# Optimization experiments

Hardware: AMD Instinct MI355X
Metric: run time of the kernel (lower is better)

Reference implementation:

```python
import math
import jax
import jax.numpy as jnp
from jax import lax

D_MODEL = 1024
BATCH = 16
SEQ = 4096
DEPTH = 4

GRID_W = 64
CTX_LEN = 256
EPS = 1e-6
D_FF = 2816
FFN_RES_W = 0.5
N_MOD = 9
HY_W = 256
SSD_HEADS = 8
SSD_HEAD_DIM = 64
SSD_W = SSD_HEADS * SSD_HEAD_DIM
SSD_GROUPS = 2
SSD_STATE = 128
SSD_CHUNK = 64
SC_W = 256
D_MIX = HY_W + SSD_W + SC_W
SHORT_K = 3
HY_ORDER = 2
HY_EMB = 33
HY_FH = 64
HY_FOUT = HY_ORDER * 2 * HY_W
HY_FAST = 0.3
HY_SLOW = 1.5
HY_TARGET = 1e-2
HY_IN = 3 * HY_W
SSD_XBC = SSD_W + 2 * SSD_GROUPS * SSD_STATE
SC_IN = 3 * SC_W
IN_SPLITS = (HY_IN, HY_IN + SSD_W, HY_IN + SSD_W + SSD_XBC, HY_IN + SSD_W + SSD_XBC + 2 * SSD_HEADS)
D_IN = IN_SPLITS[-1] + SC_IN


def rmsnorm(x, g):
    xf = x.astype(jnp.float32)
    y = xf * lax.rsqrt(jnp.mean(xf * xf, axis=-1, keepdims=True) + EPS)
    return (y * g.astype(jnp.float32)).astype(x.dtype)


def sub_in(x, g_pre, mod, i):
    return rmsnorm(x, g_pre) * (1.0 + mod[:, :, 3 * i + 1]) + mod[:, :, 3 * i]


def sub_out(x, y, g_post, mod, i, res_w):
    return x + res_w * mod[:, :, 3 * i + 2] * rmsnorm(y, g_post)


def swiglu(h, w_in, w_out):
    g, u = jnp.split(h @ w_in, 2, axis=-1)
    return (jax.nn.silu(g) * u) @ w_out


def dwconv(u, w, b, n_seg):
    bsz, L, C = u.shape
    K = w.shape[0]
    p = K // 2
    seg = L // n_seg
    up = jnp.pad(u.reshape(bsz, n_seg, seg, C), ((0, 0), (0, 0), (p, p), (0, 0)))
    y = up[:, :, 0:seg] * w[0]
    for j in range(1, K):
        y = y + up[:, :, j:j + seg] * w[j]
    if b is not None:
        y = y + b
    return y.reshape(bsz, L, C)


def hyena_filters(L, fw1, fb1, fw2, fb2, fw3, fb3, fw4, freq):
    f32 = jnp.float32
    t = jnp.linspace(0.0, 1.0, L, dtype=f32)[:, None]
    bands = (HY_EMB - 1) // 2
    w = 2.0 * math.pi * jnp.arange(L, dtype=f32)[:, None] / L
    f = jnp.linspace(1e-4, bands - 1, bands, dtype=f32)[None, :]
    z = jnp.concatenate([t, jnp.cos(f * w), -jnp.sin(f * w)], axis=-1)
    fr = freq.astype(f32)
    h = jnp.sin(fr * (z @ fw1.astype(f32) + fb1.astype(f32)))
    h = jnp.sin(fr * (h @ fw2.astype(f32) + fb2.astype(f32)))
    h = jnp.sin(fr * (h @ fw3.astype(f32) + fb3.astype(f32)))
    h = h @ fw4.astype(f32)
    deltas = jnp.linspace(math.log(HY_TARGET) / HY_SLOW, math.log(HY_TARGET) / HY_FAST, HY_W, dtype=f32)
    decay = jnp.exp(-t * jnp.abs(deltas))
    h = h.reshape(L, HY_ORDER, 2, HY_W) * decay[:, None, None, :]
    k = jnp.concatenate([h[:, :, 0], jnp.zeros((1, HY_ORDER, HY_W), f32), h[:0:-1, :, 1]], axis=0)
    return jnp.fft.rfft(k, axis=0)


def hyena_long_conv(u, kf, bias):
    L = u.shape[1]
    v, x1, x2 = jnp.split(u.astype(jnp.float32), 3, axis=-1)
    bias = bias.astype(jnp.float32)
    z = v
    for o, gate in enumerate((x1, x2)):
        zf = jnp.fft.rfft(z, n=2 * L, axis=1)
        z = gate * (jnp.fft.irfft(zf * kf[:, o], n=2 * L, axis=1)[:, :L] + bias[o] * z)
    return z


def ssd_scan(xdt, dA, Bm, Cm, h0, want_y):
    b, l, nh, p = xdt.shape
    g = Bm.shape[2]
    r = nh // g
    n = Bm.shape[-1]
    q = SSD_CHUNK
    c = l // q
    X = xdt.reshape(b, c, q, g, r, p)
    A = dA.reshape(b, c, q, g, r)
    Bc = Bm.reshape(b, c, q, g, n)
    Cc = Cm.reshape(b, c, q, g, n)
    Acs = jnp.cumsum(A, axis=2)
    A_tot = Acs[:, :, -1]
    decay_to_end = jnp.exp(A_tot[:, :, None] - Acs)
    chunk_states = jnp.einsum('bcqgn,bcqgr,bcqgrp->bcgrpn', Bc, decay_to_end, X)

    def step(h_prev, inp):
        s, a = inp
        return jnp.exp(a)[..., None, None] * h_prev + s, h_prev

    h_final, h_starts = lax.scan(step, h0, (jnp.moveaxis(chunk_states, 1, 0), jnp.moveaxis(A_tot, 1, 0)))
    if not want_y:
        return h_final
    h_starts = jnp.moveaxis(h_starts, 0, 1)
    seg = Acs[:, :, :, None] - Acs[:, :, None, :]
    mask = jnp.tril(jnp.ones((q, q), dtype=bool))[:, :, None, None]
    Lmat = jnp.exp(jnp.where(mask, seg, -jnp.inf))
    scores = jnp.einsum('bclgn,bcsgn->bclsg', Cc, Bc)
    y_diag = jnp.einsum('bclsg,bclsgr,bcsgrp->bclgrp', scores, Lmat, X)
    y_off = jnp.einsum('bclgn,bcgrpn,bclgr->bclgrp', Cc, h_starts, jnp.exp(Acs))
    return (y_diag + y_off).reshape(b, l, nh, p), h_final


def token_mixers(p, n_seg, kf, h0_f, h0_b, want_out, hy_conv_w, hy_conv_b, hy_bias, ssd_conv_w, ssd_conv_b,
                 ssd_a_log, ssd_dt_bias, ssd_d, sc_conv_w, mix_gain):
    f32 = jnp.float32
    bsz, L, _ = p.shape
    hy, z, xbc, dt_raw, scp = jnp.split(p, IN_SPLITS, axis=-1)
    xbc = jax.nn.silu(dwconv(xbc, ssd_conv_w, ssd_conv_b, n_seg)).astype(f32)
    xs, Bm, Cm = jnp.split(xbc, [SSD_W, SSD_W + SSD_GROUPS * SSD_STATE], axis=-1)
    xs = xs.reshape(bsz, L, SSD_HEADS, SSD_HEAD_DIM)
    Bm = Bm.reshape(bsz, L, SSD_GROUPS, SSD_STATE)
    Cm = Cm.reshape(bsz, L, SSD_GROUPS, SSD_STATE)
    dt = jax.nn.softplus(dt_raw.astype(f32).reshape(bsz, L, 2, SSD_HEADS) + ssd_dt_bias.astype(f32))
    a = -jnp.exp(ssd_a_log.astype(f32))
    dt_f = dt[:, :, 0]
    res_f = ssd_scan(xs * dt_f[..., None], dt_f * a[0], Bm, Cm, h0_f, want_out)
    rev = lambda t: jnp.flip(t, axis=1)
    dt_b = rev(dt[:, :, 1])
    res_b = ssd_scan(rev(xs) * dt_b[..., None], dt_b * a[1], rev(Bm), rev(Cm), h0_b, want_out)
    if not want_out:
        return None, res_f, res_b
    (y_f, h_f), (y_b, h_b) = res_f, res_b
    y = y_f + rev(y_b) + ssd_d.astype(f32)[:, None] * xs
    y_ssd = rmsnorm(y.reshape(bsz, L, SSD_W) * jax.nn.silu(z.astype(f32)), mix_gain[HY_W:HY_W + SSD_W])
    y_hy = rmsnorm(hyena_long_conv(dwconv(hy, hy_conv_w, hy_conv_b, n_seg), kf, hy_bias), mix_gain[:HY_W])
    gb, gc, hx = jnp.split(scp, 3, axis=-1)
    y_sc = rmsnorm(gb * dwconv(gc * hx, sc_conv_w, None, n_seg), mix_gain[HY_W + SSD_W:])
    out = jnp.concatenate([y_hy.astype(p.dtype), y_ssd.astype(p.dtype), y_sc], axis=-1)
    return out, h_f, h_b


def setup_inputs(seed: int = 0) -> dict:
    key = jax.random.key(seed)
    ks = iter(jax.random.split(key, 40))
    f32 = jnp.float32
    nrm = lambda shape, scale: scale * jax.random.normal(next(ks), shape, f32)
    gain = lambda shape: 1.0 + 0.02 * jax.random.normal(next(ks), shape, f32)
    x = nrm((BATCH, SEQ, D_MODEL), 1.0)
    c = nrm((BATCH, D_MODEL), 1.0)
    ctx = nrm((BATCH, CTX_LEN, D_MODEL), 1.0)
    c_ctx = nrm((D_MODEL,), 1.0)
    w_mod = nrm((DEPTH, D_MODEL, N_MOD * D_MODEL), 0.5 * D_MODEL ** -0.5)
    b_mod = nrm((DEPTH, N_MOD * D_MODEL), 0.02)
    norm_g = gain((DEPTH, 6, D_MODEL))
    ffn_w_in = nrm((DEPTH, 2, D_MODEL, 2 * D_FF), D_MODEL ** -0.5)
    ffn_w_out = nrm((DEPTH, 2, D_FF, D_MODEL), D_FF ** -0.5)
    w_in = nrm((DEPTH, D_MODEL, D_IN), D_MODEL ** -0.5)
    w_out = nrm((DEPTH, D_MIX, D_MODEL), D_MIX ** -0.5)
    hy_conv_w = nrm((DEPTH, SHORT_K, HY_IN), SHORT_K ** -0.5)
    hy_conv_b = nrm((DEPTH, HY_IN), 0.02)
    hy_fw1 = nrm((DEPTH, HY_EMB, HY_FH), HY_EMB ** -0.5)
    hy_fb1 = nrm((DEPTH, HY_FH), 0.02)
    hy_fw2 = nrm((DEPTH, HY_FH, HY_FH), HY_FH ** -0.5)
    hy_fb2 = nrm((DEPTH, HY_FH), 0.02)
    hy_fw3 = nrm((DEPTH, HY_FH, HY_FH), HY_FH ** -0.5)
    hy_fb3 = nrm((DEPTH, HY_FH), 0.02)
    hy_fw4 = nrm((DEPTH, HY_FH, HY_FOUT), HY_FH ** -0.5)
    hy_freq = gain((DEPTH, HY_FH))
    hy_bias = nrm((DEPTH, HY_ORDER, HY_W), 1.0)
    ssd_conv_w = nrm((DEPTH, SHORT_K, SSD_XBC), SHORT_K ** -0.5)
    ssd_conv_b = nrm((DEPTH, SSD_XBC), 0.02)
    ssd_a_log = jnp.log(jax.random.uniform(next(ks), (DEPTH, 2, SSD_HEADS), f32, minval=1.0, maxval=16.0))
    u = jax.random.uniform(next(ks), (DEPTH, 2, SSD_HEADS), f32)
    dt0 = jnp.exp(u * (math.log(0.1) - math.log(1e-3)) + math.log(1e-3))
    ssd_dt_bias = dt0 + jnp.log(-jnp.expm1(-dt0))
    ssd_d = gain((DEPTH, SSD_HEADS))
    sc_conv_w = nrm((DEPTH, SHORT_K, SC_W), SHORT_K ** -0.5)
    mix_gain = gain((DEPTH, D_MIX))
    return {'x': x, 'c': c, 'ctx': ctx, 'c_ctx': c_ctx, 'w_mod': w_mod, 'b_mod': b_mod, 'norm_g': norm_g,
            'ffn_w_in': ffn_w_in, 'ffn_w_out': ffn_w_out, 'w_in': w_in, 'w_out': w_out,
            'hy_conv_w': hy_conv_w, 'hy_conv_b': hy_conv_b, 'hy_fw1': hy_fw1, 'hy_fb1': hy_fb1,
            'hy_fw2': hy_fw2, 'hy_fb2': hy_fb2, 'hy_fw3': hy_fw3, 'hy_fb3': hy_fb3, 'hy_fw4': hy_fw4,
            'hy_freq': hy_freq, 'hy_bias': hy_bias, 'ssd_conv_w': ssd_conv_w, 'ssd_conv_b': ssd_conv_b,
            'ssd_a_log': ssd_a_log, 'ssd_dt_bias': ssd_dt_bias, 'ssd_d': ssd_d, 'sc_conv_w': sc_conv_w,
            'mix_gain': mix_gain}


def reference(x, c, ctx, c_ctx, w_mod, b_mod, norm_g, ffn_w_in, ffn_w_out, w_in, w_out, hy_conv_w, hy_conv_b,
              hy_fw1, hy_fb1, hy_fw2, hy_fb2, hy_fw3, hy_fb3, hy_fw4, hy_freq, hy_bias, ssd_conv_w, ssd_conv_b,
              ssd_a_log, ssd_dt_bias, ssd_d, sc_conv_w, mix_gain):
    bsz, n_lat, _ = x.shape
    rows = n_lat // GRID_W
    cbsz, ctx_len, _ = ctx.shape
    silu_c = jax.nn.silu(c)
    silu_cc = jax.nn.silu(c_ctx)
    xc = ctx
    h_zero = jnp.zeros((cbsz, SSD_GROUPS, SSD_HEADS // SSD_GROUPS, SSD_HEAD_DIM, SSD_STATE), jnp.float32)
    for l in range(DEPTH):
        last = l == DEPTH - 1
        mod_x = (silu_c @ w_mod[l] + b_mod[l]).reshape(bsz, 1, N_MOD, D_MODEL)
        mod_c = (silu_cc @ w_mod[l] + b_mod[l]).reshape(1, 1, N_MOD, D_MODEL)
        g = norm_g[l]
        mp = (hy_conv_w[l], hy_conv_b[l], hy_bias[l], ssd_conv_w[l], ssd_conv_b[l], ssd_a_log[l],
              ssd_dt_bias[l], ssd_d[l], sc_conv_w[l], mix_gain[l])
        fp = (hy_fw1[l], hy_fb1[l], hy_fw2[l], hy_fb2[l], hy_fw3[l], hy_fb3[l], hy_fw4[l], hy_freq[l])
# ... rest of the reference not shown
```

## Files before the change

kernel.hip:

```cpp
#include <hip/hip_runtime.h>
#include <hip/hip_cooperative_groups.h>
#include <cstdio>
#include <cstring>
namespace cg = cooperative_groups;

typedef unsigned short bf16_t;
typedef short bf16x8 __attribute__((ext_vector_type(8)));
typedef float f32x4 __attribute__((ext_vector_type(4)));
typedef unsigned u32x4 __attribute__((ext_vector_type(4)));
typedef unsigned u32x2 __attribute__((ext_vector_type(2)));
__device__ __forceinline__ u32x4 mk4(unsigned a, unsigned b, unsigned c, unsigned d) { return (u32x4){a, b, c, d}; }
__device__ __forceinline__ u32x4 zero_u4() { unsigned z = 0u; asm volatile("" : "+v"(z)); return (u32x4){z, z, z, z}; }
__device__ __forceinline__ u32x2 mk2(unsigned a, unsigned b) { return (u32x2){a, b}; }

constexpr int NB = 16, SEQ = 4096, DM = 1024, DEPTH = 4, LC = 256;
constexpr int TL = NB * SEQ, TC = NB * LC, TA = TL + TC;
constexpr int DFF = 2816, DIN = 3088;
constexpr int MODROW = 9 * DM;
constexpr int MODLAYER = 17 * MODROW;
constexpr int HALF_LDS = 71680;
constexpr int LDS_BYTES = 2 * HALF_LDS;
constexpr int LDS_TOTAL = LDS_BYTES + 16;
constexpr float EPS = 1e-6f;

// ... 393 lines not shown
    float v;
    if (k == 0) v = (float)i * inv_lm1;
    else {
      const int j = (k - 1) & 15;
      const double f = 1e-4 + (double)j * ((15.0 - 1e-4) / 15.0);
      double r = f * (double)i * inv_l;
      r -= floor(r);
      const float ang = 6.283185307179586f * (float)r;
      v = (k <= 16) ? cosf(ang) : -sinf(ang);
    }
    sF[idx] = v;
  }
  __syncthreads();
  const int u = tid & 63, pg = tid >> 6;
  const float fr = p.freq[l * 64 + u];
  {
    const float* W = p.fw1 + (size_t)l * 33 * 64; const float bb = p.fb1[l * 64 + u];
#pragma unroll 1
    for (int q = 0; q < 4; ++q) {
      const int ps = pg * 4 + q; float a = bb;
      for (int k = 0; k < 33; ++k) a += sF[ps * 33 + k] * W[k * 64 + u];
      sH1[ps * 64 + u] = sinf(fr * a);
    }
  }
  __syncthreads();
  {
    const float* W = p.fw2 + (size_t)l * 64 * 64; const float bb = p.fb2[l * 64 + u];
#pragma unroll 1
    for (int q = 0; q < 4; ++q) {
      const int ps = pg * 4 + q; float a = bb;
      for (int k = 0; k < 64; ++k) a += sH1[ps * 64 + k] * W[k * 64 + u];
      sH2[ps * 64 + u] = sinf(fr * a);
    }
  }
  __syncthreads();
  {
    const float* W = p.fw3 + (size_t)l * 64 * 64; const float bb = p.fb3[l * 64 + u];
#pragma unroll 1
    for (int q = 0; q < 4; ++q) {
      const int ps = pg * 4 + q; float a = bb;
      for (int k = 0; k < 64; ++k) a += sH2[ps * 64 + k] * W[k * 64 + u];
      sH3[ps * 64 + u] = sinf(fr * a);
    }
  }
  __syncthreads();
  const float* W4 = p.fw4 + (size_t)l * 64 * 1024;
  const float a0 = -3.0701134573253944f, a1 = -15.350567286626972f;
  for (int cc = 0; cc < 4; ++cc) {
    const int col = tid + 256 * cc;
    const int o = col >> 9, dr = (col >> 8) & 1, ch = col & 255;
    const float dl = fabsf(a0 + (float)ch * ((a1 - a0) / 255.f));
    for (int half = 0; half < 2; ++half) {
      float acc[8];
#pragma unroll
      for (int q = 0; q < 8; ++q) acc[q] = 0.f;
      for (int k = 0; k < 64; ++k) {
        const float wv = W4[k * 1024 + col];
#pragma unroll
        for (int q = 0; q < 8; ++q) acc[q] += sH3[(half * 8 + q) * 64 + k] * wv;
      }
#pragma unroll
      for (int q = 0; q < 8; ++q) {
        const int i = pos0 + half * 8 + q;
        const float t = (float)i * inv_lm1;
        const float v = acc[q] * expf(-t * dl);
        float* kb = (L == SEQ) ? p.kfl + (size_t)(o * 256 + ch) * 8192 : p.kfc + (size_t)(o * 256 + ch) * 512;
        const int mid = (L == SEQ) ? 4096 : 256;
        const int idx = (dr == 0) ? mid + i : ((i >= 1) ? mid - i : 0);
        kb[idx] = v;
      }
    }
  }
}

__device__ __forceinline__ void prep_mod_item(const Params& p, int it, char* smem, int wvi) {
  const int tid = otid(wvi), lane = tid & 63, w = tid >> 6;
  const int l2 = it / 144, col0 = (it - l2 * 144) * 64;
  float* sS = reinterpret_cast<float*>(smem);
  float* sR = sS + 17 * 256;
  float acc[17];
#pragma unroll
  for (int m = 0; m < 17; ++m) acc[m] = 0.f;
  for (int kc = 0; kc < 4; ++kc) {
    __syncthreads();
    for (int idx = tid; idx < 17 * 256; idx += 256) {
      const int m = idx >> 8, k = idx & 255;
      const float v = (m < 16) ? p.c[m * DM + kc * 256 + k] : p.c_ctx[kc * 256 + k];
      sS[idx] = v * __builtin_amdgcn_rcpf(1.f + expf(-v));
    }
    __syncthreads();
    const float* Wp = p.w_mod + ((size_t)l2 * DM + kc * 256 + w * 64) * MODROW + col0 + lane;
    for (int kk = 0; kk < 64; ++kk) {
      const float wv = Wp[(size_t)kk * MODROW];
      const float* sp = sS + w * 64 + kk;
#pragma unroll
      for (int m = 0; m < 17; ++m) acc[m] += sp[m * 256] * wv;
    }
  }
  __syncthreads();
#pragma unroll
  for (int m = 0; m < 17; ++m) sR[(w * 17 + m) * 64 + lane] = acc[m];
  __syncthreads();
  for (int idx = tid; idx < 17 * 64; idx += 256) {
    const int m = idx >> 6, cl = idx & 63;
    float s = p.b_mod[l2 * MODROW + col0 + cl];
#pragma unroll
    for (int ww = 0; ww < 4; ++ww) s += sR[(ww * 17 + m) * 64 + cl];
    p.mod[(size_t)(l2 * 17 + m) * MODROW + col0 + cl] = s;
  }
}

__device__ __forceinline__ int perm32(int rho) { const int n = rho >> 4, i = rho & 15; return 8 * (i >> 2) + 4 * n + (i & 3); }
__device__ __forceinline__ int srccol(int mode, int n) {
  if (mode == 0) return (n & ~31) + perm32(n & 31);
  if (mode == 1) {
    const int tile = n >> 8, r = n & 255, bj = r >> 7, wc = (r >> 5) & 3, q = (r >> 4) & 1, i = r & 15;
    return (q ? DFF : 0) + tile * 128 + wc * 32 + (i >> 2) * 8 + bj * 4 + (i & 3);
  }
  const int L = (n & ~31) + perm32(n & 31);
  if (L < 2304) return L;
  if (L < 3072) return L + 16;
  if (L < 3088) return L - 768;
  return -1;
}

__device__ __forceinline__ void prep_conv_item(const Params& p, int l, int it, char* smem, int wvi) {
  const int tid = otid(wvi);
  const float* src; bf16_t* dst; int ld, K, mode, KT;
  if (it < 2816) { const int i = it / 1408; it -= i * 1408; src = p.ffn_w_in + (size_t)(l * 2 + i) * DM * 2 * DFF; dst = i ? p.wFin1 : p.wFin0; ld = 2 * DFF; K = DM; mode = 1; KT = 16; }
  else if (it < 4224) { it -= 2816; const int i = it / 704; it -= i * 704; src = p.ffn_w_out + (size_t)(l * 2 + i) * DFF * DM; dst = i ? p.wFout1 : p.wFout0; ld = DM; K = DFF; mode = 0; KT = 44; }
  else if (it < 5056) { it -= 4224; src = p.w_in + (size_t)l * DM * DIN; dst = p.wIn; ld = DIN; K = DM; mode = 2; KT = 16; }
  else { it -= 5056; src = p.w_out + (size_t)l * DM * DM; dst = p.wOut; ld = DM; K = DM; mode = 0; KT = 16; }
  const int ntile = it / KT, ktile = it - ntile * KT;
  const int n0 = ntile * 64, k0 = ktile * 64;
  float* sT = reinterpret_cast<float*>(smem);
  __syncthreads();
#pragma unroll 4
  for (int i = 0; i < 16; ++i) {
    const int idx = tid + 256 * i, k = idx >> 6, n = idx & 63;
    const int sc = srccol(mode, n0 + n);
    sT[k * 65 + n] = (sc >= 0) ? src[(size_t)(k0 + k) * ld + sc] : 0.f;
  }
  __syncthreads();
#pragma unroll
  for (int i = 0; i < 2; ++i) {
    const int idx = tid + 256 * i, n = idx >> 3, kg = idx & 7;
    float f[8];
#pragma unroll
    for (int j = 0; j < 8; ++j) f[j] = sT[(kg * 8 + j) * 65 + n];
    *reinterpret_cast<u32x4*>(dst + (size_t)(n0 + n) * K + k0 + kg * 8) = pack8(f);
  }
}

__device__ __forceinline__ void prep_phase(const Params& p, int l, char* smem, int wvi, int part) {
  const int nfilt = 272, nmod = (l == 0) ? 576 : 0;
  constexpr int FOUT1_LO = 3520, FOUT1_N = 704, NCONV = 5312;
  if (part == 0) {
    const int total = nfilt + nmod + NCONV;
    for (int it = obid(wvi); it < total; it += vgrid()) {
      if (it < nfilt) prep_filter_item(p, l, it, smem, wvi);
      else if (it < nfilt + nmod) prep_mod_item(p, it - nfilt, smem, wvi);
      else prep_conv_item(p, l, it - nfilt - nmod, smem, wvi);
    }
  } else if (part == 1) {
    const int total = nfilt + NCONV - FOUT1_N;
    for (int j = obid(wvi) - 128; j < total; j += vgrid() - 128) {
      if (j < nfilt) prep_filter_item(p, l, j, smem, wvi);
      else { const int c = j - nfilt; prep_conv_item(p, l, c < FOUT1_LO ? c : c + FOUT1_N, smem, wvi); }
    }
  } else {
    for (int j = obid(wvi); j < FOUT1_N; j += vgrid()) prep_conv_item(p, l, FOUT1_LO + j, smem, wvi);
  }
}

__device__ __forceinline__ void conv_ssd_item(const Params& p, int l, int item, int wvi) {
  const int sg = item >> 2, cc = item & 3;
  const int tid = otid(wvi), cg8 = tid & 31, pc = tid >> 5;
  const int col = cc * 256 + cg8 * 8;
  int segbase, PL;
  if (sg < 1024) { segbase = sg * 64; PL = 8; } else { segbase = TL + (sg - 1024) * 256; PL = 32; }
  bf16_t* base = p.big + (size_t)TA * 1280 + (size_t)segbase * 1024 + col;
  float w0[8], w1[8], w2[8], bb[8];
  {
    const float* cw = p.ssd_conv_w + (size_t)l * 3 * 1024 + col;
    const float* cb = p.ssd_conv_b + (size_t)l * 1024 + col;
#pragma unroll
    for (int i = 0; i < 8; ++i) { w0[i] = cw[i]; w1[i] = cw[1024 + i]; w2[i] = cw[2048 + i]; bb[i] = cb[i]; }
  }
  const int r0 = pc * PL;
  const u32x4 zero = zero_u4();
  const u32x4 hprev = (pc > 0) ? *reinterpret_cast<const u32x4*>(base + (size_t)(r0 - 1) * 1024) : zero;
  const u32x4 hnext = (pc < 7) ? *reinterpret_cast<const u32x4*>(base + (size_t)(r0 + PL) * 1024) : zero;
  const u32x4 cur0 = *reinterpret_cast<const u32x4*>(base + (size_t)r0 * 1024);
  __syncthreads();
  float fp[8], fc[8], fn[8];
  unpack8(hprev, fp); unpack8(cur0, fc);
  for (int k = 0; k < PL; k += 8) {
    u32x4 rows[8];
#pragma unroll
    for (int j = 0; j < 8; ++j)
      rows[j] = (k + j + 1 < PL) ? *reinterpret_cast<const u32x4*>(base + (size_t)(r0 + k + j + 1) * 1024) : hnext;
#pragma unroll
    for (int j = 0; j < 8; ++j) {
      unpack8(rows[j], fn);
      float o[8];
#pragma unroll
      for (int i = 0; i < 8; ++i) o[i] = silu_f(w0[i] * fp[i] + w1[i] * fc[i] + w2[i] * fn[i] + bb[i]);
      *reinterpret_cast<u32x4*>(base + (size_t)(r0 + k + j) * 1024) = pack8(o);
#pragma unroll
      for (int i = 0; i < 8; ++i) { fp[i] = fc[i]; fc[i] = fn[i]; }
    }
  }
}

__device__ __forceinline__ void conv_hy_item(const Params& p, int l, int item, char* smem, int wvi) {
  const int tid = otid(wvi);
  const int pi = item / 3, part = item - pi * 3;
  int tok0; bool hasPrev = false, hasNext = false;
  if (pi < 1024) tok0 = pi * 64;
  else { const int j = pi - 1024, qq = j & 3; tok0 = TL + (j >> 2) * 256 + qq * 64; hasPrev = qq > 0; hasNext = qq < 3; }
  bf16_t* sIn = reinterpret_cast<bf16_t*>(smem);
  bf16_t* sOut = sIn + 66 * 264;
  const bf16_t* ph = p.big + part * 256;
  __syncthreads();
  for (int slot = tid; slot < 66 * 32; slot += 256) {
    const int r = slot >> 5, c8 = slot & 31;
    const bool valid = (r == 0) ? hasPrev : ((r == 65) ? hasNext : true);
    u32x4 v = zero_u4();
    if (valid) v = *reinterpret_cast<const u32x4*>(ph + (size_t)(tok0 - 1 + r) * 768 + c8 * 8);
    *reinterpret_cast<u32x4*>(sIn + r * 264 + c8 * 8) = v;
  }
  __syncthreads();
  {
    const int c = tid, ch = part * 256 + c;
    const float* cw = p.hy_conv_w + (size_t)l * 3 * 768 + ch;
    const float w0 = cw[0], w1 = cw[768], w2 = cw[1536], bb = p.hy_conv_b[l * 768 + ch];
    float a = bf2f(sIn[c]), b = bf2f(sIn[264 + c]);
#pragma unroll 8
    for (int t = 0; t < 64; ++t) {
      const float cn = bf2f(sIn[(t + 2) * 264 + c]);
      sOut[c * 66 + t] = f2bf(w0 * a + w1 * b + w2 * cn + bb);
      a = b; b = cn;
    }
  }
  __syncthreads();
#pragma unroll
  for (int i = 0; i < 4; ++i) {
    const int slot = tid + 256 * i, c = slot >> 2, q4 = slot & 3;
    const unsigned* sp = reinterpret_cast<const unsigned*>(sOut + c * 66 + q4 * 16);
    u32x4 v0 = mk4(sp[0], sp[1], sp[2], sp[3]), v1 = mk4(sp[4], sp[5], sp[6], sp[7]);
    bf16_t* dp = p.hyT + (size_t)(part * 256 + c) * TA + tok0 + q4 * 16;
    *reinterpret_cast<u32x4*>(dp) = v0;
    *reinterpret_cast<u32x4*>(dp + 8) = v1;
  }
}

__device__ __forceinline__ void shortconv_tokens(const Params& p, int l, int wvi) {
  const int tid = otid(wvi); const int lane = tid & 63, w = tid >> 6;
  const int nw = vgrid() * 4;
  const bf16_t* ps = p.big + (size_t)TA * 2304;
  const int ch = lane * 4;
  float w0[4], w1[4], w2[4], gn[4];
#pragma unroll
  for (int i = 0; i < 4; ++i) {
    w0[i] = p.sc_conv_w[l * 768 + ch + i]; w1[i] = p.sc_conv_w[l * 768 + 256 + ch + i]; w2[i] = p.sc_conv_w[l * 768 + 512 + ch + i];
    gn[i] = p.mix_gain[l * 1024 + 768 + ch + i];
  }
  const int per = (TA + nw - 1) / nw, gw = obid(wvi) * 4 + w;
  const int r0 = gw * per, r1 = min(TA, r0 + per);
  if (r0 >= r1) return;
  const u32x2 z2 = mk2(0u, 0u);
  u32x2 gcp = z2, hxp = z2, gcc, hxc, gbc, gcn = z2, hxn = z2, gbn = z2;
  if (r0 > 0) { gcp = *reinterpret_cast<const u32x2*>(ps + (size_t)(r0 - 1) * 768 + 256 + ch); hxp = *reinterpret_cast<const u32x2*>(ps + (size_t)(r0 - 1) * 768 + 512 + ch); }
  gbc = *reinterpret_cast<const u32x2*>(ps + (size_t)r0 * 768 + ch);
  gcc = *reinterpret_cast<const u32x2*>(ps + (size_t)r0 * 768 + 256 + ch);
  hxc = *reinterpret_cast<const u32x2*>(ps + (size_t)r0 * 768 + 512 + ch);
  for (int tok = r0; tok < r1; ++tok) {
    if (tok + 1 < TA) {
      const bf16_t* np = ps + (size_t)(tok + 1) * 768 + ch;
      gbn = *reinterpret_cast<const u32x2*>(np); gcn = *reinterpret_cast<const u32x2*>(np + 256); hxn = *reinterpret_cast<const u32x2*>(np + 512);
    }
    int ps_, sl;
    if (tok < TL) { ps_ = tok & 63; sl = 64; } else { ps_ = (tok - TL) & 255; sl = 256; }
    const float mp = (ps_ > 0) ? 1.f : 0.f, mn = (ps_ < sl - 1) ? 1.f : 0.f;
    float v[4];
    v[0] = lo2f(gbc.x) * (mp * w0[0] * lo2f(gcp.x) * lo2f(hxp.x) + w1[0] * lo2f(gcc.x) * lo2f(hxc.x) + mn * w2[0] * lo2f(gcn.x) * lo2f(hxn.x));
    v[1] = hi2f(gbc.x) * (mp * w0[1] * hi2f(gcp.x) * hi2f(hxp.x) + w1[1] * hi2f(gcc.x) * hi2f(hxc.x) + mn * w2[1] * hi2f(gcn.x) * hi2f(hxn.x));
    v[2] = lo2f(gbc.y) * (mp * w0[2] * lo2f(gcp.y) * lo2f(hxp.y) + w1[2] * lo2f(gcc.y) * lo2f(hxc.y) + mn * w2[2] * lo2f(gcn.y) * lo2f(hxn.y));
    v[3] = hi2f(gbc.y) * (mp * w0[3] * hi2f(gcp.y) * hi2f(hxp.y) + w1[3] * hi2f(gcc.y) * hi2f(hxc.y) + mn * w2[3] * hi2f(gcn.y) * hi2f(hxn.y));
    float ss = wave_sum(v[0] * v[0] + v[1] * v[1] + v[2] * v[2] + v[3] * v[3]);
    const float rstd = rsqrtf(ss * (1.f / 256.f) + EPS);
    *reinterpret_cast<u32x2*>(p.bufA + (size_t)tok * DM + 768 + ch) =
        mk2(pk2(v[0] * rstd * gn[0], v[1] * rstd * gn[1]), pk2(v[2] * rstd * gn[2], v[3] * rstd * gn[3]));
    gcp = gcc; hxp = hxc; gcc = gcn; hxc = hxn; gbc = gbn;
  }
}

__device__ __forceinline__ void conv_phase(const Params& p, int l, char* smem, int wvi) {
  const int n_ssd = 1040 * 4, n_hy = 1088 * 3;
  for (int it = obid(wvi); it < n_ssd; it += vgrid()) conv_ssd_item(p, l, it, wvi);
  for (int it = obid(wvi); it < n_hy; it += vgrid()) conv_hy_item(p, l, it, smem, wvi);
  shortconv_tokens(p, l, wvi);
}

typedef short s16x4 __attribute__((ext_vector_type(4)));
__device__ __forceinline__ bf16x8 tr8(const bf16_t* T, int stride, int srow0, int col0, int lane) {
  const int quad = lane >> 4, q = (lane & 15) >> 2, pp = lane & 3;
  const bf16_t* a0 = T + (srow0 + 8 * quad + q) * stride + col0 + 4 * pp;
  const s16x4 lo = __builtin_amdgcn_ds_read_tr16_b64_v4i16((GLAS s16x4*)a0);
  const s16x4 hi = __builtin_amdgcn_ds_read_tr16_b64_v4i16((GLAS s16x4*)(a0 + 4 * stride));
  return (bf16x8){lo[0], lo[1], lo[2], lo[3], hi[0], hi[1], hi[2], hi[3]};
}
__device__ __forceinline__ float bperm_f(int src_lane, float v) { return __int_as_float(__builtin_amdgcn_ds_bpermute(src_lane << 2, __float_as_int(v))); }

__device__ __forceinline__ void ssd_scan_item(const Params& p, int l, int item, char* smem, int wvi) {
  const int tid = otid(wvi), lane = tid & 63, w = tid >> 6, l16 = lane & 15, quad = lane >> 4;
  const int wg_ = item >> 1, xcd_ = wg_ & 7, k_ = wg_ >> 3, j_ = k_ & 7, G_ = (k_ >> 3) * 8 + xcd_;
  const int ph = item & 1, dir = j_ & 1, b = G_ >> 1, g = G_ & 1, h = g * 4 + (j_ >> 1);
  const bool last = (l == DEPTH - 1);
  bf16_t* sC = reinterpret_cast<bf16_t*>(smem);
  bf16_t* sB = sC + 64 * 136;
  bf16_t* sXd = sB + 64 * 136;
  bf16_t* sXw = sXd + 64 * 36;
  bf16_t* sM = sXw + 64 * 36;
  bf16_t* sH0 = sM + 64 * 72;
// ... 205 lines not shown
    *reinterpret_cast<u32x4*>(sZ + bl * 4608 + (s >> 6) * 72 + (s & 63)) = v;
  }
  __syncthreads();
  f32x4 acc[4][4];
#pragma unroll
  for (int a = 0; a < 4; ++a)
#pragma unroll
    for (int b2 = 0; b2 < 4; ++b2) acc[a][b2] = zero4();
  const bf16_t* zw = sZ + w * 4608;
  auto ldG = [&](const bf16_t* cp, int q0) -> bf16x8 {
    const unsigned* pp = reinterpret_cast<const unsigned*>(cp + q0);
    u32x4 t = {pp[0], pp[1], pp[2], pp[3]};
    return __builtin_bit_cast(bf16x8, t);
  };
  const bf16_t* cE = sE;
  const bf16_t* cO = sO - 2;
  const int qb = 4096 - 2 * l16 + 8 * quad;
  bf16x8 e_p32 = ldG(cE, qb + 64 * 63 + 32), e_0 = ldG(cE, qb + 64 * 63), e_m32 = ldG(cE, qb + 64 * 63 - 32);
  bf16x8 o_p32 = ldG(cO, qb + 64 * 63 + 32), o_0 = ldG(cO, qb + 64 * 63), o_m32 = ldG(cO, qb + 64 * 63 - 32);
  const bf16_t* zrow0 = sZ + 4 * 4608;
  bf16x8 bcur[4][2], bnxt[4][2];
  auto ldB = [&](int d1v, bf16x8 (&bd)[4][2]) {
#pragma unroll
    for (int nt = 0; nt < 4; ++nt) {
      const int s1 = 16 * nt + l16 - d1v;
      const bf16_t* bp = ((unsigned)s1 < 64u) ? (zw + s1 * 72) : zrow0;
      bd[nt][0] = ldfrag(bp + 8 * quad);
      bd[nt][1] = ldfrag(bp + 32 + 8 * quad);
    }
  };
  ldB(-63, bcur);
#define HY_SEG(D0, D1, NT0, NT1) \
  _Pragma("unroll 1") for (int d1 = (D0); d1 <= (D1); ++d1) { \
    const int dn = (d1 < 63) ? d1 + 1 : 63; \
    const int qn = qb - 64 * dn; \
    const bf16x8 ne0 = ldG(cE, qn), nem = ldG(cE, qn - 32), no0 = ldG(cO, qn), nom = ldG(cO, qn - 32); \
    ldB(dn, bnxt); \
    _Pragma("unroll") for (int nt = (NT0); nt <= (NT1); ++nt) { \
      acc[0][nt] = mfma16(e_0, bcur[nt][0], acc[0][nt]);   acc[1][nt] = mfma16(o_0, bcur[nt][0], acc[1][nt]); \
      acc[2][nt] = mfma16(e_m32, bcur[nt][0], acc[2][nt]); acc[3][nt] = mfma16(o_m32, bcur[nt][0], acc[3][nt]); \
      acc[0][nt] = mfma16(e_p32, bcur[nt][1], acc[0][nt]); acc[1][nt] = mfma16(o_p32, bcur[nt][1], acc[1][nt]); \
      acc[2][nt] = mfma16(e_0, bcur[nt][1], acc[2][nt]);   acc[3][nt] = mfma16(o_0, bcur[nt][1], acc[3][nt]); \
    } \
    e_p32 = e_m32; o_p32 = o_m32; e_0 = ne0; e_m32 = nem; o_0 = no0; o_m32 = nom; \
    _Pragma("unroll") for (int nt = 0; nt < 4; ++nt) { bcur[nt][0] = bnxt[nt][0]; bcur[nt][1] = bnxt[nt][1]; } \
  }
  HY_SEG(-63, -48, 0, 0)
  HY_SEG(-47, -32, 0, 1)
  HY_SEG(-31, -16, 0, 2)
  HY_SEG(-15, 15, 0, 3)
  HY_SEG(16, 31, 1, 3)
  HY_SEG(32, 47, 2, 3)
  HY_SEG(48, 63, 3, 3)
#undef HY_SEG
  const float bias = p.hy_bias[l * 512 + o * 256 + c];
  const int bglob = bg * 4 + w;
#pragma unroll
  for (int h = 0; h < 2; ++h)
#pragma unroll
    for (int nt = 0; nt < 4; ++nt) {
      const int t1 = 16 * nt + l16;
      const f32x4 ye = acc[2 * h][nt], yo = acc[2 * h + 1][nt];
#pragma unroll
      for (int j = 0; j < 4; ++j) {
        const int t2 = 32 * h + 2 * (4 * quad + j);
        const unsigned zo = *reinterpret_cast<const unsigned*>(zw + t1 * 72 + t2);
        const size_t gi = (size_t)bglob * SEQ + t1 * 64 + t2;
        const unsigned gt = *reinterpret_cast<const unsigned*>(grow + gi);
        const float r0 = lo2f(gt) * (ye[j] + bias * lo2f(zo)), r1 = hi2f(gt) * (yo[j] + bias * hi2f(zo));
        *reinterpret_cast<unsigned*>(zrow + gi) = pk2(r0, r1);
      }
    }
}

__device__ __forceinline__ void hy_ctx_item(const Params& p, int l, int o, int item, char* smem, int wvi) {
  const int tid = otid(wvi);
  const int c = item >> 1, bh = item & 1;
  float* sK = reinterpret_cast<float*>(smem);
  float* sZc = sK + 512;
  const float* kf = p.kfc + (size_t)(o * 256 + c) * 512;
  bf16_t* zrow = p.hyT + (size_t)c * TA + TL + bh * 2048;
  const bf16_t* grow = p.hyT + (size_t)((o + 1) * 256 + c) * TA + TL + bh * 2048;
  __syncthreads();
  for (int i = tid; i < 512; i += 256) sK[i] = (i >= 1) ? kf[i] : 0.f;
  for (int i = tid; i < 2048; i += 256) sZc[(i >> 8) * 257 + (i & 255)] = bf2f(zrow[i]);
  __syncthreads();
  const int b = tid >> 5, tq = tid & 31;
  float acc[8];
#pragma unroll
  for (int i = 0; i < 8; ++i) acc[i] = 0.f;
  float tw[8];
#pragma unroll
  for (int i = 0; i < 8; ++i) tw[i] = sK[256 + tq * 8 + i];
#pragma unroll 8
  for (int s = 0; s < 256; ++s) {
    const float zv = sZc[b * 257 + s];
#pragma unroll
    for (int i = 0; i < 8; ++i) acc[i] += tw[i] * zv;
#pragma unroll
    for (int i = 7; i > 0; --i) tw[i] = tw[i - 1];
    tw[0] = sK[(256 + tq * 8 - s - 1) & 511];
  }
  const float bias = p.hy_bias[l * 512 + o * 256 + c];
  float res[8];
#pragma unroll
  for (int i = 0; i < 8; ++i) {
    const int t = tq * 8 + i;
    res[i] = bf2f(grow[b * 256 + t]) * (acc[i] + bias * sZc[b * 257 + t]);
  }
  __syncthreads();
  *reinterpret_cast<u32x4*>(zrow + b * 256 + tq * 8) = pack8(res);
}

__device__ __forceinline__ void hy_final_item(const Params& p, int l, int pi, char* smem, int wvi) {
  const int tid = otid(wvi), lane = tid & 63, w = tid >> 6;
  const int tok0 = pi * 64;
  bf16_t* sZ = reinterpret_cast<bf16_t*>(smem);
  float* sRed = reinterpret_cast<float*>(sZ + 256 * 66);
  float* sRs = sRed + 256;
  __syncthreads();
#pragma unroll
  for (int i = 0; i < 8; ++i) {
    const int slot = tid + 256 * i, c = slot >> 3, part = slot & 7;
    const u32x4 v = *reinterpret_cast<const u32x4*>(p.hyT + (size_t)c * TA + tok0 + part * 8);
    unsigned* d = reinterpret_cast<unsigned*>(sZ + c * 66 + part * 8);
    d[0] = v.x; d[1] = v.y; d[2] = v.z; d[3] = v.w;
  }
  __syncthreads();
  {
    const int t = tid & 63, qd = tid >> 6;
    float ss = 0.f;
    for (int c = qd * 64; c < qd * 64 + 64; ++c) { const float v = bf2f(sZ[c * 66 + t]); ss += v * v; }
    sRed[qd * 64 + t] = ss;
  }
  __syncthreads();
  if (tid < 64) sRs[tid] = rsqrtf((sRed[tid] + sRed[64 + tid] + sRed[128 + tid] + sRed[192 + tid]) * (1.f / 256.f) + EPS);
  __syncthreads();
  const int ch = lane * 4;
  float gn[4];
#pragma unroll
  for (int i = 0; i < 4; ++i) gn[i] = p.mix_gain[l * 1024 + ch + i];
  for (int tt = 0; tt < 16; ++tt) {
    const int t = w * 16 + tt; const float rs = sRs[t];
    const float v0 = bf2f(sZ[(ch + 0) * 66 + t]) * rs * gn[0], v1 = bf2f(sZ[(ch + 1) * 66 + t]) * rs * gn[1];
    const float v2 = bf2f(sZ[(ch + 2) * 66 + t]) * rs * gn[2], v3 = bf2f(sZ[(ch + 3) * 66 + t]) * rs * gn[3];
    *reinterpret_cast<u32x2*>(p.bufA + (size_t)(tok0 + t) * DM + ch) = mk2(pk2(v0, v1), pk2(v2, v3));
  }
}

constexpr int NPHASES = 2 + 13 * DEPTH;

__device__ __forceinline__ void run_phase(const Params& p, int ph, char* smem0, int wvi) {
  char* smem = smem0 + (wvi >> 2) * HALF_LDS;
  if (ph == 0) { prep_phase(p, 0, smem, wvi, 0); return; }
  NormCfg cf;
  if (ph == 1) {
    cf.src_lat = p.x; cf.src_ctx = p.ctx; cf.xs = p.xs; cf.out32 = nullptr; cf.y = nullptr; cf.g_post = nullptr; cf.mod_post = nullptr;
    cf.gate_i = 0; cf.res_w = 0.f; cf.g_pre = p.norm_g; cf.mod_pre = p.mod; cf.shift_i = 0; cf.h = p.bufA; cf.rows = TA;
    norm_phase(cf, wvi); return;
  }
  const int l = (ph - 2) / 13, s = (ph - 2) - l * 13;
  const bool last = (l == DEPTH - 1);
  const float* g = p.norm_g + (size_t)l * 6 * DM;
  const float* modl = p.mod + (size_t)l * MODLAYER;
  const float* xs_lat = (l == 0 && s <= 2) ? p.x : nullptr;
  const float* xs_ctx = (l == 0 && s <= 2) ? p.ctx : nullptr;
  switch (s) {
    case 0: gemm_phase(p, l, p.bufA, p.wFin0, TA, 2 * DFF, DM, EPI_SWIGLU, p.big, smem0, wvi); break;
    case 1: gemm_phase(p, l, p.big, p.wFout0, TA, DM, DFF, EPI_PLAIN, p.bufB, smem0, wvi); break;
    case 2:
      cf.src_lat = xs_lat; cf.src_ctx = xs_ctx; cf.xs = p.xs; cf.out32 = nullptr; cf.y = p.bufB; cf.g_post = g + DM; cf.mod_post = modl;
      cf.gate_i = 2; cf.res_w = 0.5f; cf.g_pre = g + 2 * DM; cf.mod_pre = modl; cf.shift_i = 3; cf.h = p.bufA; cf.rows = TA;
      norm_phase(cf, wvi); break;
    case 3: gemm_phase(p, l, p.bufA, p.wIn, TA, 3328, DM, EPI_INPROJ, nullptr, smem0, wvi); break;
    case 4: conv_phase(p, l, smem, wvi); break;
    case 5: {
      for (int it = obid(wvi); it < 512; it += vgrid()) ssd_scan_item(p, l, it, smem, wvi);
      const int nctx = last ? 0 : 512;
      for (int it = obid(wvi); it < 1024 + nctx; it += vgrid()) {
        if (it < nctx) hy_ctx_item(p, l, 0, it, smem, wvi); else hy_lat_item(p, l, 0, it - nctx, smem, wvi);
      }
    } break;
    case 6: {
      const int nctx = last ? 0 : 512;
      for (int it = obid(wvi); it < 1024 + nctx; it += vgrid()) {
        if (it < nctx) hy_ctx_item(p, l, 1, it, smem, wvi); else hy_lat_item(p, l, 1, it - nctx, smem, wvi);
      }
      ssd_combine_tokens(p, l, last ? TL : TA, wvi);
    } break;
    case 7: {
      const int np = last ? 1024 : 1088;
      for (int it = obid(wvi); it < np; it += vgrid()) hy_final_item(p, l, it, smem, wvi);
    } break;
    case 8: gemm_phase(p, l, p.bufA, p.wOut, last ? TL : TA, DM, DM, EPI_PLAIN, p.bufB, smem0, wvi); break;
    case 9:
      cf.src_lat = nullptr; cf.src_ctx = nullptr; cf.xs = p.xs; cf.out32 = nullptr; cf.y = p.bufB; cf.g_post = g + 3 * DM; cf.mod_post = modl;
      cf.gate_i = 5; cf.res_w = 1.0f; cf.g_pre = g + 4 * DM; cf.mod_pre = modl; cf.shift_i = 6; cf.h = p.bufA; cf.rows = last ? TL : TA;
      norm_phase(cf, wvi); break;
    case 10: gemm_phase(p, l, p.bufA, p.wFin1, last ? TL : TA, 2 * DFF, DM, EPI_SWIGLU, p.big, smem0, wvi); break;
    case 11:
      gemm_phase(p, l, p.big, p.wFout1, last ? TL : TA, DM, DFF, EPI_PLAIN, p.bufB, smem0, wvi);
      if (!last && blockIdx.x >= 64) prep_phase(p, l + 1, smem, wvi, 1);
      break;
    case 12:
      cf.src_lat = nullptr; cf.src_ctx = nullptr; cf.xs = p.xs; cf.out32 = last ? p.out : nullptr; cf.y = p.bufB; cf.g_post = g + 5 * DM; cf.mod_post = modl;
      cf.gate_i = 8; cf.res_w = 0.5f; cf.rows = last ? TL : TA;
      if (!last) { cf.g_pre = g + 6 * DM; cf.mod_pre = modl + MODLAYER; cf.shift_i = 0; cf.h = p.bufA; }
      else { cf.g_pre = nullptr; cf.mod_pre = nullptr; cf.shift_i = 0; cf.h = nullptr; }
      norm_phase(cf, wvi);
      if (!last) prep_phase(p, l + 1, smem, wvi, 2);
      break;
  }
}


#define XB_TMO      128
#define XB_XCNT(j)  (256  + 64 * (j))
#define XB_XSUB(j)  (1280 + 64 * (j))
#define XB_XGEN(j)  (2304 + 64 * (j))
#define XB_TOP      3328
#define XB_TOPGEN   3392
#define XCD_BAR_WORDS 3456
#define XB_SPIN_CAP (1u << 18)
__device__ __forceinline__ unsigned xb_ld(unsigned* p)              { return __hip_atomic_load(p, __ATOMIC_RELAXED, __HIP_MEMORY_SCOPE_AGENT); }
__device__ __forceinline__ unsigned xb_add(unsigned* p, unsigned v) { return __hip_atomic_fetch_add(p, v, __ATOMIC_RELAXED, __HIP_MEMORY_SCOPE_AGENT); }
__device__ __forceinline__ unsigned xb_xcc_id() { return (unsigned)__builtin_amdgcn_s_getreg((3 << 11) | 20) & 0xFu; }
#define XB_SPIN(cond, bar) do { unsigned _sp = 0; while (cond) { __builtin_amdgcn_s_sleep(1); \
    if ((++_sp & 255u) == 0u) { if (xb_ld(&(bar)[XB_TMO])) break; if (_sp > XB_SPIN_CAP) { atomicAdd(&(bar)[XB_TMO], 1u); break; } } } } while (0)
struct XcdBarrier { unsigned* bar; unsigned x; volatile GLAS unsigned* st; };
__device__ __forceinline__ void xcd_barrier_complete(unsigned* bar, unsigned x, unsigned& nloc, unsigned& nx) {
  const unsigned G = gridDim.x * gridDim.y * gridDim.z;
  unsigned sum, cnt, mine, sp = 0u;
  for (;;) {
    sum = 0u; cnt = 0u; mine = 0u;
#pragma unroll
    for (unsigned j = 0; j < 16; ++j) { const unsigned c = xb_ld(&bar[XB_XCNT(j)]); sum += c; cnt += (c > 0u) ? 1u : 0u; mine = (j == x) ? c : mine; }
    if (sum == G) break;
    __builtin_amdgcn_s_sleep(1);
    if ((++sp & 255u) == 0u) { if (xb_ld(&bar[XB_TMO])) break; if (sp > XB_SPIN_CAP) { atomicAdd(&bar[XB_TMO], 1u); break; } }
  }
  nloc = mine > 0u ? mine : 1u; nx = cnt > 0u ? cnt : 1u;
}
__device__ __forceinline__ void xcd_barrier(unsigned* bar_, volatile GLAS unsigned* st_, int wvi) {
  asm volatile("s_waitcnt vmcnt(0)" ::: "memory");
  __syncthreads();
  if (wvi == 0 && lane_id() == 0) {
    XcdBarrier b; b.bar = bar_; b.x = xb_xcc_id(); b.st = st_;
    unsigned* bar = b.bar;
    __builtin_amdgcn_s_waitcnt(0);
    unsigned nloc = b.st[0], nx = b.st[1];
    if (nloc == 0u) { xcd_barrier_complete(bar, b.x, nloc, nx); b.st[0] = nloc; b.st[1] = nx; }
    const unsigned old = xb_add(&bar[XB_XSUB(b.x)], 1u);
    const unsigned gen = old / nloc;
    if (old + 1u == (gen + 1u) * nloc) {
      __builtin_amdgcn_fence(__ATOMIC_RELEASE, "agent");
      asm volatile("s_waitcnt vmcnt(0)" ::: "memory");
      const unsigned og = xb_add(&bar[XB_TOP], 1u);
      const unsigned tg = og / nx;
      if (og + 1u == (tg + 1u) * nx) xb_add(&bar[XB_TOPGEN], 1u);
      else XB_SPIN(xb_ld(&bar[XB_TOPGEN]) == tg, bar);
      __builtin_amdgcn_fence(__ATOMIC_ACQUIRE, "agent");
      xb_add(&bar[XB_XGEN(b.x)], 1u);
      asm volatile("s_waitcnt vmcnt(0)" ::: "memory");
    } else {
      XB_SPIN(xb_ld(&bar[XB_XGEN(b.x)]) == gen, bar);
      __builtin_amdgcn_fence(__ATOMIC_ACQUIRE, "agent");
      asm volatile("s_waitcnt vmcnt(0)" ::: "memory");
    }
  }
  __syncthreads();
}

__global__ void __launch_bounds__(512) mega(Params p) {
  extern __shared__ __attribute__((aligned(16))) char smem[];
  cg::grid_group grid = cg::this_grid();
  const int wvi = __builtin_amdgcn_readfirstlane((int)(threadIdx.x >> 6));
  volatile GLAS unsigned* st = (volatile GLAS unsigned*)(smem + LDS_BYTES);
  if (threadIdx.x == 0) { st[0] = 0u; st[1] = 0u; st[2] = 0u; st[3] = 0u; (void)xb_add(&p.bar[XB_XCNT(xb_xcc_id())], 1u); }
  __syncthreads();
  for (int ph = p.ph_lo; ph < p.ph_hi; ++ph) {
    run_phase(p, ph, smem, wvi);
    if (ph + 1 < p.ph_hi) {
      if (ph == p.ph_lo) grid.sync();
      else xcd_barrier(p.bar, (volatile GLAS unsigned*)(smem + LDS_BYTES), wvi);
    }
  }
}

extern "C" void kernel_launch(void* const* d_in, const int* in_sizes, int n_in, void* d_out, int out_size, void* d_ws, size_t ws_size,
                              hipStream_t stream) {
  static int grid_blocks = 0;
  if (!grid_blocks) {
    int dev = 0, cus = 0, per_cu = 0;
    hipGetDevice(&dev);
    hipDeviceGetAttribute(&cus, hipDeviceAttributeMultiprocessorCount, dev);
    hipFuncSetAttribute((const void*)mega, hipFuncAttributeMaxDynamicSharedMemorySize, LDS_TOTAL);
    hipOccupancyMaxActiveBlocksPerMultiprocessor(&per_cu, (const void*)mega, 512, LDS_TOTAL);
    if (per_cu < 1) per_cu = 1;
    if (per_cu > 1) per_cu = 1;
    grid_blocks = cus * per_cu;
    fprintf(stderr, "kernel_launch: cus %d per_cu %d grid %d ws %zu\n", cus, per_cu, grid_blocks, ws_size);
  }
  Params p;
  memset(&p, 0, sizeof(p));
  const float* const* in = reinterpret_cast<const float* const*>(d_in);
  p.x = in[0]; p.c = in[1]; p.ctx = in[2]; p.c_ctx = in[3]; p.w_mod = in[4]; p.b_mod = in[5]; p.norm_g = in[6];
  p.ffn_w_in = in[7]; p.ffn_w_out = in[8]; p.w_in = in[9]; p.w_out = in[10]; p.hy_conv_w = in[11]; p.hy_conv_b = in[12];
  p.fw1 = in[13]; p.fb1 = in[14]; p.fw2 = in[15]; p.fb2 = in[16]; p.fw3 = in[17]; p.fb3 = in[18]; p.fw4 = in[19];
  p.freq = in[20]; p.hy_bias = in[21]; p.ssd_conv_w = in[22]; p.ssd_conv_b = in[23]; p.a_log = in[24]; p.dt_bias = in[25];
  p.ssd_d = in[26]; p.sc_conv_w = in[27]; p.mix_gain = in[28];
  p.out = reinterpret_cast<float*>(d_out);
  char* ws = reinterpret_cast<char*>(d_ws);
  size_t off = 0;
  auto take = [&](size_t bytes) -> char* { char* r = ws + off; off += (bytes + 255) & ~(size_t)255; return r; };
  p.wFin0 = (bf16_t*)take((size_t)2 * DFF * DM * 2);
  p.wFin1 = (bf16_t*)take((size_t)2 * DFF * DM * 2);
  p.wFout0 = (bf16_t*)take((size_t)DM * DFF * 2);
  p.wFout1 = (bf16_t*)take((size_t)DM * DFF * 2);
  p.wIn = (bf16_t*)take((size_t)3328 * DM * 2);
  p.wOut = (bf16_t*)take((size_t)DM * DM * 2);
  p.bufA = (bf16_t*)take((size_t)TA * DM * 2);
  p.bufB = (bf16_t*)take((size_t)TA * DM * 2);
  p.big = (bf16_t*)take((size_t)TA * 3072 * 2);
  p.hyT = (bf16_t*)take((size_t)3 * 256 * TA * 2);
  p.xs = (bf16_t*)take((size_t)TA * DM * 2);
  p.mod = (float*)take((size_t)DEPTH * MODLAYER * 4);
  p.kfl = (float*)take((size_t)2 * 256 * 8192 * 4);
  p.kfc = (float*)take((size_t)2 * 256 * 512 * 4);
  p.dtb = (float*)take((size_t)TA * 16 * 4);
  p.bar = (unsigned*)take((size_t)XCD_BAR_WORDS * 4);
  if (off > ws_size) { fprintf(stderr, "kernel_launch: workspace too small: need %zu have %zu\n", off, ws_size); return; }
  hipMemsetAsync(p.bar, 0, (size_t)XCD_BAR_WORDS * 4, stream);
#ifndef MK_MULTI
  p.ph_lo = 0; p.ph_hi = NPHASES;
  void* args[] = {&p};
  hipError_t e = hipLaunchCooperativeKernel((const void*)mega, dim3(grid_blocks), dim3(512), args, LDS_TOTAL, stream);
  if (e != hipSuccess) fprintf(stderr, "cooperative launch failed: %s (grid %d)\n", hipGetErrorString(e), grid_blocks);
#else
  for (int ph = 0; ph < NPHASES; ++ph) {
    p.ph_lo = ph; p.ph_hi = ph + 1;
    hipLaunchKernelGGL(mega, dim3(grid_blocks), dim3(512), LDS_TOTAL, stream, p);
  }
#endif
}
```

Measured before the change: 16.67 ms.

## Split weight prep into per-matrix subsets and overlap them with GEMM tails

Replaces the monolithic prep phase with a mask-driven prep_sub that converts only selected weight groups. Phase 0 now prepares just the modulation and the first FFN input weights. The remaining layer-0 weights, and part of the next layer's FIN0, are converted by idle blocks during the tails of the FFN GEMM phases. Start offsets rotate across the groups to balance work. This shortens the serial startup prep and hides conversion behind GEMMs. The risk is that later phases may read weights that have not yet been converted if the ordering is wrong.

```diff
diff --git a/kernel.hip b/kernel.hip
--- a/kernel.hip
+++ b/kernel.hip
@@ -569,25 +569,18 @@
   }
 }
 
-__device__ __forceinline__ void prep_phase(const Params& p, int l, char* smem, int wvi, int part) {
-  const int nfilt = 272, nmod = (l == 0) ? 576 : 0;
-  constexpr int FOUT1_LO = 3520, FOUT1_N = 704, NCONV = 5312;
-  if (part == 0) {
-    const int total = nfilt + nmod + NCONV;
-    for (int it = obid(wvi); it < total; it += vgrid()) {
-      if (it < nfilt) prep_filter_item(p, l, it, smem, wvi);
-      else if (it < nfilt + nmod) prep_mod_item(p, it - nfilt, smem, wvi);
-      else prep_conv_item(p, l, it - nfilt - nmod, smem, wvi);
-    }
-  } else if (part == 1) {
-    const int total = nfilt + NCONV - FOUT1_N;
-    for (int j = obid(wvi) - 128; j < total; j += vgrid() - 128) {
-      if (j < nfilt) prep_filter_item(p, l, j, smem, wvi);
-      else { const int c = j - nfilt; prep_conv_item(p, l, c < FOUT1_LO ? c : c + FOUT1_N, smem, wvi); }
-    }
-  } else {
-    for (int j = obid(wvi); j < FOUT1_N; j += vgrid()) prep_conv_item(p, l, FOUT1_LO + j, smem, wvi);
-  }
+enum { PS_FILT = 1, PS_MOD = 2, PS_FIN0 = 4, PS_FIN1 = 8, PS_FOUT0 = 16, PS_FOUT1 = 32, PS_WIN = 64, PS_WOUT = 128, PS_ALLCONV = 4 | 8 | 16 | 32 | 64 | 128 };
+__device__ __forceinline__ void prep_sub(const Params& p, int l, char* smem, int wvi, int vb, int nvb, int mask) {
+  int off = 0;
+  auto start = [&](int n) -> int { int j = (vb - off) % nvb; if (j < 0) j += nvb; off = (off + n) % nvb; return j; };
+  if (mask & PS_FILT) for (int j = start(272); j < 272; j += nvb) prep_filter_item(p, l, j, smem, wvi);
+  if (mask & PS_MOD) for (int j = start(576); j < 576; j += nvb) prep_mod_item(p, j, smem, wvi);
+  if (mask & PS_FIN0) for (int j = start(1408); j < 1408; j += nvb) prep_conv_item(p, l, j, smem, wvi);
+  if (mask & PS_FIN1) for (int j = start(1408); j < 1408; j += nvb) prep_conv_item(p, l, 1408 + j, smem, wvi);
+  if (mask & PS_FOUT0) for (int j = start(704); j < 704; j += nvb) prep_conv_item(p, l, 2816 + j, smem, wvi);
+  if (mask & PS_FOUT1) for (int j = start(704); j < 704; j += nvb) prep_conv_item(p, l, 3520 + j, smem, wvi);
+  if (mask & PS_WIN) for (int j = start(832); j < 832; j += nvb) prep_conv_item(p, l, 4224 + j, smem, wvi);
+  if (mask & PS_WOUT) for (int j = start(256); j < 256; j += nvb) prep_conv_item(p, l, 5056 + j, smem, wvi);
 }
 
 __device__ __forceinline__ void conv_ssd_item(const Params& p, int l, int item, int wvi) {
@@ -1099,7 +1092,7 @@
 
 __device__ __forceinline__ void run_phase(const Params& p, int ph, char* smem0, int wvi) {
   char* smem = smem0 + (wvi >> 2) * HALF_LDS;
-  if (ph == 0) { prep_phase(p, 0, smem, wvi, 0); return; }
+  if (ph == 0) { prep_sub(p, 0, smem, wvi, obid(wvi), vgrid(), PS_MOD | PS_FIN0); return; }
   NormCfg cf;
   if (ph == 1) {
     cf.src_lat = p.x; cf.src_ctx = p.ctx; cf.xs = p.xs; cf.out32 = nullptr; cf.y = nullptr; cf.g_post = nullptr; cf.mod_post = nullptr;
@@ -1113,8 +1106,17 @@
   const float* xs_lat = (l == 0 && s <= 2) ? p.x : nullptr;
   const float* xs_ctx = (l == 0 && s <= 2) ? p.ctx : nullptr;
   switch (s) {
-    case 0: gemm_phase(p, l, p.bufA, p.wFin0, TA, 2 * DFF, DM, EPI_SWIGLU, p.big, smem0, wvi); break;
-    case 1: gemm_phase(p, l, p.big, p.wFout0, TA, DM, DFF, EPI_PLAIN, p.bufB, smem0, wvi); break;
+    case 0:
+      gemm_phase(p, l, p.bufA, p.wFin0, TA, 2 * DFF, DM, EPI_SWIGLU, p.big, smem0, wvi);
+      if (l == 0 && blockIdx.x >= 96) prep_sub(p, 0, smem, wvi, obid(wvi) - 192, vgrid() - 192, PS_FOUT0 | PS_WIN);
+      break;
+    case 1:
+      gemm_phase(p, l, p.big, p.wFout0, TA, DM, DFF, EPI_PLAIN, p.bufB, smem0, wvi);
+      if (blockIdx.x >= 64) {
+        if (l == 0) prep_sub(p, 0, smem, wvi, obid(wvi) - 128, vgrid() - 128, PS_FILT | PS_FIN1 | PS_FOUT1 | PS_WOUT);
+        else if (!last) prep_sub(p, l + 1, smem, wvi, obid(wvi) - 128, vgrid() - 128, PS_FIN0);
+      }
+      break;
     case 2:
       cf.src_lat = xs_lat; cf.src_ctx = xs_ctx; cf.xs = p.xs; cf.out32 = nullptr; cf.y = p.bufB; cf.g_post = g + DM; cf.mod_post = modl;
       cf.gate_i = 2; cf.res_w = 0.5f; cf.g_pre = g + 2 * DM; cf.mod_pre = modl; cf.shift_i = 3; cf.h = p.bufA; cf.rows = TA;
@@ -1147,7 +1149,7 @@
     case 10: gemm_phase(p, l, p.bufA, p.wFin1, last ? TL : TA, 2 * DFF, DM, EPI_SWIGLU, p.big, smem0, wvi); break;
     case 11:
       gemm_phase(p, l, p.big, p.wFout1, last ? TL : TA, DM, DFF, EPI_PLAIN, p.bufB, smem0, wvi);
-      if (!last && blockIdx.x >= 64) prep_phase(p, l + 1, smem, wvi, 1);
+      if (!last && blockIdx.x >= 64) prep_sub(p, l + 1, smem, wvi, obid(wvi) - 128, vgrid() - 128, PS_FILT | PS_FIN1 | PS_FOUT0 | PS_WIN | PS_WOUT | (l == 0 ? PS_FIN0 : 0));
       break;
     case 12:
       cf.src_lat = nullptr; cf.src_ctx = nullptr; cf.xs = p.xs; cf.out32 = last ? p.out : nullptr; cf.y = p.bufB; cf.g_post = g + 5 * DM; cf.mod_post = modl;
@@ -1155,7 +1157,7 @@
       if (!last) { cf.g_pre = g + 6 * DM; cf.mod_pre = modl + MODLAYER; cf.shift_i = 0; cf.h = p.bufA; }
       else { cf.g_pre = nullptr; cf.mod_pre = nullptr; cf.shift_i = 0; cf.h = nullptr; }
       norm_phase(cf, wvi);
-      if (!last) prep_phase(p, l + 1, smem, wvi, 2);
+      if (!last) prep_sub(p, l + 1, smem, wvi, obid(wvi), vgrid(), PS_FOUT1);
       break;
   }
 }
```

Measured after the change: 16.63 ms. Within noise of the previous version (-0.3%).
